# Optimization experiments

Measured on AMD Instinct MI355X. Metric: run time of the kernel, lower is better.

## Reference

```python
import jax, jax.numpy as jnp
from jax import lax
import numpy as np

D_MODEL = 1024
BATCH = 32
SEQ = 256
DEPTH = 2
DEC_BATCH = 2
DEC_SEQ = 1024
PAST_LEN = 256

GRID_W = 64
HEAD_DIM = 64
A_HEADS = 4
A_KV_HEADS = 2
B_HEADS = 6
B_KV_HEADS = 2
C_HEADS = 6
A_DIM = A_HEADS * HEAD_DIM
B_DIM = B_HEADS * HEAD_DIM
C_DIM = C_HEADS * HEAD_DIM
MIX_DIM = A_DIM + B_DIM + C_DIM
WINDOW = 128
Q_BLK = 128
W_RANK = 64
A_RANK = 64
G_RANK = 128
FF_DIM = -(-8 * D_MODEL // (3 * 256)) * 256
ROPE_THETA = 10000.0
ROPE_PAIRS_AXIS = HEAD_DIM // 4
NORM_EPS = 1e-6
GN_EPS = 64e-5
NEG_INF = -1e30
IN_SPLITS = (A_DIM, A_KV_HEADS * HEAD_DIM, A_KV_HEADS * HEAD_DIM,
             B_DIM, B_KV_HEADS * HEAD_DIM, B_KV_HEADS * HEAD_DIM,
             C_DIM, C_DIM, C_DIM, W_RANK, A_RANK, G_RANK)
IN_COLS = sum(IN_SPLITS)


def rms_norm(x, g):
    xf = x.astype(jnp.float32)
    y = xf * lax.rsqrt(jnp.mean(xf * xf, axis=-1, keepdims=True) + NORM_EPS)
    return y.astype(x.dtype) * g


def rope_2d(x):
    T = x.shape[1]
    rows = T // GRID_W
    f32 = jnp.float32
    row = jnp.repeat(jnp.arange(rows), GRID_W).astype(f32)
    col = (jnp.arange(T) % GRID_W).astype(f32)
    freqs = ROPE_THETA ** (-jnp.arange(ROPE_PAIRS_AXIS, dtype=f32) / ROPE_PAIRS_AXIS)
    ang = jnp.concatenate([row[:, None] * freqs, col[:, None] * freqs], axis=-1)[None, :, None, :]
    cos, sin = jnp.cos(ang), jnp.sin(ang)
    xf = x.astype(f32)
    half = HEAD_DIM // 2
    x1, x2 = xf[..., :half], xf[..., half:]
    return jnp.concatenate([x1 * cos - x2 * sin, x1 * sin + x2 * cos], axis=-1).astype(x.dtype)


def dense_attn(q, k, v, sink=None):
    B, T, Hq, D = q.shape
    Hkv = k.shape[2]
    G = Hq // Hkv
    nb = T // Q_BLK
    scale = D ** -0.5
    qb = jnp.moveaxis(q.reshape(B, nb, Q_BLK, Hkv, G, D), 1, 0)

    def one_block(qi):
        s = jnp.einsum('bqhgd,bshd->bhgqs', qi, k).astype(jnp.float32) * scale
        if sink is None:
            p = jax.nn.softmax(s, axis=-1)
        else:
            sl = jnp.broadcast_to(sink.astype(jnp.float32).reshape(Hkv, G)[None, :, :, None, None],
                                  s.shape[:-1] + (1,))
            p = jax.nn.softmax(jnp.concatenate([s, sl], axis=-1), axis=-1)[..., :-1]
        return jnp.einsum('bhgqs,bshd->bqhgd', p.astype(v.dtype), v)

    o = lax.map(one_block, qb)
    return jnp.moveaxis(o, 0, 1).reshape(B, T, Hq, D)


def window_attn(q, k, v, k_ctx, v_ctx, sink):
    B, T, Hq, D = q.shape
    Hkv = k.shape[2]
    G = Hq // Hkv
    nb = T // Q_BLK
    scale = D ** -0.5
    qb = q.reshape(B, nb, Q_BLK, Hkv, G, D)

    def band(t):
        tp = jnp.pad(t, ((0, 0), (Q_BLK, Q_BLK), (0, 0), (0, 0))).reshape(B, nb + 2, Q_BLK, Hkv, D)
        return jnp.concatenate([tp[:, :-2], tp[:, 1:-1], tp[:, 2:]], axis=2)

    kb, vb = band(k), band(v)
    blk = jnp.arange(nb)[:, None] * Q_BLK
    qpos = blk + jnp.arange(Q_BLK)[None, :]
    kpos = blk - Q_BLK + jnp.arange(3 * Q_BLK)[None, :]
    mask = ((jnp.abs(kpos[:, None, :] - qpos[:, :, None]) <= WINDOW)
            & (kpos[:, None, :] >= 0) & (kpos[:, None, :] < T))
    s_loc = jnp.einsum('bnqhgd,bnkhd->bnhgqk', qb, kb).astype(jnp.float32) * scale
    s_loc = jnp.where(mask[None, :, None, None], s_loc, NEG_INF)
    s_ctx = jnp.einsum('bnqhgd,bshd->bnhgqs', qb, k_ctx).astype(jnp.float32) * scale
    s_sink = jnp.broadcast_to(sink.astype(jnp.float32).reshape(Hkv, G)[None, None, :, :, None, None],
                              s_loc.shape[:-1] + (1,))
    p = jax.nn.softmax(jnp.concatenate([s_loc, s_ctx, s_sink], axis=-1), axis=-1)
    n_loc = 3 * Q_BLK
    n_ctx = k_ctx.shape[1]
    p_loc = p[..., :n_loc].astype(v.dtype)
    p_ctx = p[..., n_loc:n_loc + n_ctx].astype(v.dtype)
    o = (jnp.einsum('bnhgqk,bnkhd->bnqhgd', p_loc, vb)
         + jnp.einsum('bnhgqs,bshd->bnqhgd', p_ctx, v_ctx))
    return o.reshape(B, T, Hq, D)


def wkv_step(S, inp):
    r, w, k, v, a, b = inp
    sa = jnp.einsum('bhvk,bhk->bhv', S, a)
    S = S * w[:, :, None, :] + sa[..., None] * b[:, :, None, :] + v[..., None] * k[:, :, None, :]
    y = jnp.einsum('bhvk,bhk->bhv', S, r)
    return S, y


def rwkv_mix(r, k, v, xw, xa, xg, P, l, init_state):
    dtype = r.dtype
    f32 = jnp.float32
    B, T, _ = r.shape
    r, k, v, xw, xa, xg = (t.astype(f32) for t in (r, k, v, xw, xa, xg))

    def heads(t):
        return t.reshape(B, T, C_HEADS, HEAD_DIM)

    g = jax.nn.sigmoid(xg) @ P['c_g_up'][l].astype(f32)
    tw = jnp.tanh(xw)
    kk = heads(k * P['c_k_k'][l].astype(f32))
    kk = kk * lax.rsqrt(jnp.sum(kk * kk, axis=-1, keepdims=True) + 1e-12)
    rh, vh = heads(r), heads(v)
    r_k = P['c_r_k'][l].astype(f32)
    y_sum = jnp.zeros_like(rh)
    bonus = jnp.zeros_like(rh)
    finals = []
    for d in range(2):
        wlog = -jax.nn.softplus(-(P['c_w0'][l, d].astype(f32) + tw @ P['c_w_up'][l, d].astype(f32))) - 0.5
        decay = jnp.exp(-jnp.exp(wlog))
        a = jax.nn.sigmoid(P['c_a0'][l, d].astype(f32) + xa @ P['c_a_up'][l, d].astype(f32))
        kt = heads(k * (1.0 + (a - 1.0) * P['c_k_a'][l].astype(f32)))
        ah = heads(a)
        xs = tuple(jnp.moveaxis(t, 1, 0) for t in (rh, heads(decay), kt, vh, -kk, kk * ah))
        S_fin, y = lax.scan(wkv_step, init_state[:, d].astype(f32), xs, reverse=(d == 1))
        y_sum = y_sum + jnp.moveaxis(y, 0, 1)
        bonus = bonus + jnp.sum(rh * kt * r_k, axis=-1, keepdims=True) * vh
        finals.append(S_fin)
    mu = jnp.mean(y_sum, axis=-1, keepdims=True)
    var = jnp.mean(jnp.square(y_sum - mu), axis=-1, keepdims=True)
    yn = ((y_sum - mu) * lax.rsqrt(var + GN_EPS)).reshape(B, T, C_DIM)
    o = (yn * P['c_ln_w'][l].astype(f32) + P['c_ln_b'][l].astype(f32) + bonus.reshape(B, T, C_DIM)) * g
    return o.astype(dtype), jnp.stack(finals, axis=1)


def mixer(h, P, l, ctx_cache):
    B, T, _ = h.shape
    z = h @ P['w_in'][l]
    split_points = np.cumsum(IN_SPLITS)[:-1].tolist()
    aq, ak, av, bq, bk, bv, cr, ck, cv, cw, ca, cg = jnp.split(z, split_points, axis=-1)
    aq = aq.reshape(B, T, A_HEADS, HEAD_DIM)
    ak = ak.reshape(B, T, A_KV_HEADS, HEAD_DIM)
    av = av.reshape(B, T, A_KV_HEADS, HEAD_DIM)
    bq = rms_norm(bq.reshape(B, T, B_HEADS, HEAD_DIM), P['b_q_norm'][l])
    bk = rms_norm(bk.reshape(B, T, B_KV_HEADS, HEAD_DIM), P['b_k_norm'][l])
    bv = bv.reshape(B, T, B_KV_HEADS, HEAD_DIM)
    if ctx_cache is None:
        oa = dense_attn(aq, ak, av, P['a_sink'][l])
        ob = dense_attn(bq, bk, bv)
        init = jnp.zeros((B, 2, C_HEADS, HEAD_DIM, HEAD_DIM), jnp.float32)
        oc, st = rwkv_mix(cr, ck, cv, cw, ca, cg, P, l, init)
        cache = (ak, av, bk, bv, st)
    else:
        ka_c, va_c, kb_c, vb_c, st_c = ctx_cache
        oa = window_attn(rope_2d(aq), rope_2d(ak), av, ka_c, va_c, P['a_sink'][l])
        ob = dense_attn(rope_2d(bq),
                        jnp.concatenate([kb_c, rope_2d(bk)], axis=1),
                        jnp.concatenate([vb_c, bv], axis=1))
        oc, _ = rwkv_mix(cr, ck, cv, cw, ca, cg, P, l, st_c)
        cache = None
    o = jnp.concatenate([oa.reshape(B, T, A_DIM), ob.reshape(B, T, B_DIM), oc], axis=-1) @ P['w_out'][l]
    return o, cache


def trunk_layer(x, mod, P, l, ctx_cache):
    shift1, scale1, gate1, shift2, scale2, gate2 = jnp.split(mod, 6, axis=-1)
    h = rms_norm(x, P['norm_mix_pre'][l]) * (1.0 + scale1) + shift1
    o, cache = mixer(h, P, l, ctx_cache)
    x = x + gate1 * rms_norm(o, P['norm_mix_post'][l])
    h = rms_norm(x, P['norm_ffn_pre'][l]) * (1.0 + scale2) + shift2
    gu = h @ P['w_gu'][l]
    f = (jax.nn.silu(gu[..., :FF_DIM]) * gu[..., FF_DIM:]) @ P['w_down'][l]
    x = x + gate2 * rms_norm(f, P['norm_ffn_post'][l])
    return x, cache


def setup_inputs(seed: int = 0) -> dict:
    key = jax.random.key(seed)
    ks = iter(jax.random.split(key, 48))
    f32 = jnp.float32

    def nrm(shape, scale):
        return jax.random.normal(next(ks), shape, f32) * scale

    return {
        'x_prompt': nrm((BATCH, SEQ, D_MODEL), 1.0),
        'x_sample': nrm((DEC_BATCH, DEC_SEQ, D_MODEL), 1.0),
        'cache_a_k': nrm((DEC_BATCH, DEPTH, PAST_LEN, A_KV_HEADS, HEAD_DIM), 1.0),
        'cache_a_v': nrm((DEC_BATCH, DEPTH, PAST_LEN, A_KV_HEADS, HEAD_DIM), 1.0),
        'cache_b_k': nrm((DEC_BATCH, DEPTH, PAST_LEN, B_KV_HEADS, HEAD_DIM), 1.0),
        'cache_b_v': nrm((DEC_BATCH, DEPTH, PAST_LEN, B_KV_HEADS, HEAD_DIM), 1.0),
        'state_c': nrm((DEC_BATCH, DEPTH, 2, C_HEADS, HEAD_DIM, HEAD_DIM), 0.3),
        'c': nrm((DEC_BATCH, D_MODEL), 1.0),
        'c_ctx': nrm((D_MODEL,), 1.0),
        'w_mod': nrm((DEPTH, D_MODEL, 6 * D_MODEL), D_MODEL ** -0.5),
        'b_mod': nrm((DEPTH, 6 * D_MODEL), 0.02),
        'norm_mix_pre': 1.0 + nrm((DEPTH, D_MODEL), 0.05),
        'norm_mix_post': 1.0 + nrm((DEPTH, D_MODEL), 0.05),
        'norm_ffn_pre': 1.0 + nrm((DEPTH, D_MODEL), 0.05),
        'norm_ffn_post': 1.0 + nrm((DEPTH, D_MODEL), 0.05),
        'w_in': nrm((DEPTH, D_MODEL, IN_COLS), D_MODEL ** -0.5),
        'w_out': nrm((DEPTH, MIX_DIM, D_MODEL), MIX_DIM ** -0.5),
        'a_sink': nrm((DEPTH, A_HEADS), 0.5),
        'b_q_norm': 1.0 + nrm((DEPTH, HEAD_DIM), 0.05),
        'b_k_norm': 1.0 + nrm((DEPTH, HEAD_DIM), 0.05),
        'c_w0': jax.random.uniform(next(ks), (DEPTH, 2, C_DIM), f32, -5.0, 0.5),
        'c_w_up': nrm((DEPTH, 2, W_RANK, C_DIM), 0.1),
        'c_a0': nrm((DEPTH, 2, C_DIM), 0.1),
        'c_a_up': nrm((DEPTH, 2, A_RANK, C_DIM), 0.1),
        'c_g_up': nrm((DEPTH, G_RANK, C_DIM), G_RANK ** -0.5),
        'c_k_k': 0.85 + nrm((DEPTH, C_DIM), 0.05),
        'c_k_a': 1.0 + nrm((DEPTH, C_DIM), 0.05),
        'c_r_k': nrm((DEPTH, C_HEADS, HEAD_DIM), 0.1),
        'c_ln_w': 1.0 + nrm((DEPTH, C_DIM), 0.05),
        'c_ln_b': nrm((DEPTH, C_DIM), 0.02),
        'w_gu': nrm((DEPTH, D_MODEL, 2 * FF_DIM), D_MODEL ** -0.5),
        'w_down': nrm((DEPTH, FF_DIM, D_MODEL), FF_DIM ** -0.5),
    }


def reference(x_prompt, x_sample, cache_a_k, cache_a_v, cache_b_k, cache_b_v, state_c, c, c_ctx,
              w_mod, b_mod, norm_mix_pre, norm_mix_post, norm_ffn_pre, norm_ffn_post, w_in, w_out,
              a_sink, b_q_norm, b_k_norm, c_w0, c_w_up, c_a0, c_a_up, c_g_up, c_k_k, c_k_a, c_r_k,
# ... rest of the reference not shown
```

## Files before the change

### kernel.hip

```cpp
#include <hip/hip_runtime.h>
#include <hip/hip_bf16.h>
#include <hip/hip_cooperative_groups.h>
#include <cstdio>
#include <cstdint>
namespace cg = cooperative_groups;

typedef unsigned short bf16_t;
using bf16x8 = __attribute__((ext_vector_type(8))) short;
using f32x4 = __attribute__((ext_vector_type(4))) float;

#ifndef REP_GEMM
#define REP_GEMM 1
#endif
#ifndef REP_MIX
#define REP_MIX 1
#endif
#ifndef REP_P0
#define REP_P0 1
#endif
#ifndef REP_R0
#define REP_R0 1
#endif
#ifndef REP_BAR
#define REP_BAR 0
// ... 100 lines not shown
  return v;
}
template <int CTRL>
__device__ __forceinline__ float dppf(float x) {
  return __builtin_bit_cast(float, __builtin_amdgcn_mov_dpp(__builtin_bit_cast(int, x), CTRL, 0xf, 0xf, true));
}
constexpr int DPP_XOR1 = 0xB1, DPP_XOR2 = 0x4E, DPP_ROR4 = 0x124, DPP_ROR8 = 0x128;
__device__ __forceinline__ float row16_sum(float v) {
  v += dppf<DPP_XOR1>(v);
  v += dppf<DPP_XOR2>(v);
  v += dppf<DPP_ROR4>(v);
  v += dppf<DPP_ROR8>(v);
  return v;
}
__device__ __forceinline__ f32x4 mfma16(bf16x8 a, bf16x8 b, f32x4 c) {
  return __builtin_amdgcn_mfma_f32_16x16x32_bf16(a, b, c, 0, 0, 0);
}

__device__ __forceinline__ void transpose_tile(const float* __restrict__ src, int K, int N, bf16_t* __restrict__ dst,
                                               int tile, bool perm, float* lds) {
  const int nkt = K / 64, nnt = N / 64, per = nkt * nnt;
  const int lyr = tile / per, r = tile % per, kt = r / nnt, nt = r % nnt;
  src += (size_t)lyr * K * N;
  dst += (size_t)lyr * K * N;
  const int tid = opq_tid();
#pragma unroll
  for (int i = 0; i < 16; ++i) {
    const int row = (tid >> 6) + 4 * i;
    lds[row * 65 + (tid & 63)] = src[(size_t)(kt * 64 + row) * N + nt * 64 + (tid & 63)];
  }
  __syncthreads();
#pragma unroll
  for (int it = 0; it < 2; ++it) {
    const int idx = tid + it * 256, n = idx >> 3, kc = idx & 7;
    uint4 v;
    v.x = pk_bf16(lds[(kc * 8 + 0) * 65 + n], lds[(kc * 8 + 1) * 65 + n]);
    v.y = pk_bf16(lds[(kc * 8 + 2) * 65 + n], lds[(kc * 8 + 3) * 65 + n]);
    v.z = pk_bf16(lds[(kc * 8 + 4) * 65 + n], lds[(kc * 8 + 5) * 65 + n]);
    v.w = pk_bf16(lds[(kc * 8 + 6) * 65 + n], lds[(kc * 8 + 7) * 65 + n]);
    const int col = nt * 64 + n;
    int prow = col;
    if (perm) {
      if (col < FF) prow = (col >> 5) * 64 + (col & 31);
      else { const int c2 = col - FF; prow = (c2 >> 5) * 64 + 32 + (c2 & 31); }
    }
    *(uint4*)(dst + (size_t)prow * K + kt * 64 + kc * 8) = v;
  }
  __syncthreads();
}

__device__ __forceinline__ void gemv_item(const Params& p, int item, float* lds) {
  const int l = item / 192, n0 = (item % 192) * 32;
  const int tid = opq_tid();
  float* s_c = lds;
  float* red = lds + 3072;
  for (int i = tid; i < 3072; i += 256) {
    const int ci = i >> 10, k = i & 1023;
    const float x = (ci == 0) ? p.c_ctx[k] : p.c[(ci - 1) * 1024 + k];
    s_c[i] = x * sigmoidf_(x);
  }
  __syncthreads();
  const int kg = tid >> 5, col = tid & 31;
  const float* w = p.w_mod + (size_t)l * 1024 * 6144 + (size_t)(kg * 128) * 6144 + n0 + col;
  float a0 = 0.f, a1 = 0.f, a2 = 0.f;
#pragma unroll 32
  for (int k = 0; k < 128; ++k) {
    const float wv = __builtin_nontemporal_load(w + (size_t)k * 6144);
    a0 += s_c[kg * 128 + k] * wv;
    a1 += s_c[1024 + kg * 128 + k] * wv;
    a2 += s_c[2048 + kg * 128 + k] * wv;
  }
  red[(kg * 3 + 0) * 32 + col] = a0;
  red[(kg * 3 + 1) * 32 + col] = a1;
  red[(kg * 3 + 2) * 32 + col] = a2;
  __syncthreads();
  if (tid < 96) {
    const int ci = tid >> 5, cc = tid & 31;
    float sum = p.b_mod[l * 6144 + n0 + cc];
#pragma unroll
    for (int g = 0; g < 8; ++g) sum += red[(g * 3 + ci) * 32 + cc];
    ((float*)(p.ws + WS_MOD))[(l * 3 + ci) * 6144 + n0 + cc] = sum;
  }
  __syncthreads();
}

constexpr int WL_IN = 16 * 40, WL_OUT = 16 * 16, WL_GU = 16 * 88, WL_DN = 44 * 16, WL_UP = 2 * 6, WL_G = 2 * 6;
constexpr int WL_TOTAL = WL_IN + WL_OUT + WL_GU + WL_DN + 2 * WL_UP + WL_G;
__device__ __forceinline__ void weight_item(const Params& p, int layer, int r, float* lds) {
  if (r < WL_IN) { transpose_tile(p.w_in, 1024, IN_COLS, (bf16_t*)(p.ws + WS_WT_IN), layer * WL_IN + r, false, lds); return; }
  r -= WL_IN;
  if (r < WL_OUT) { transpose_tile(p.w_out, 1024, 1024, (bf16_t*)(p.ws + WS_WT_OUT), layer * WL_OUT + r, false, lds); return; }
  r -= WL_OUT;
  if (r < WL_GU) { transpose_tile(p.w_gu, 1024, GU, (bf16_t*)(p.ws + WS_WT_GU), layer * WL_GU + r, true, lds); return; }
  r -= WL_GU;
  if (r < WL_DN) { transpose_tile(p.w_down, FF, 1024, (bf16_t*)(p.ws + WS_WT_DN), layer * WL_DN + r, false, lds); return; }
  r -= WL_DN;
  if (r < WL_UP) { transpose_tile(p.c_w_up, 64, 384, (bf16_t*)(p.ws + WS_WUPT), layer * WL_UP + r, false, lds); return; }
  r -= WL_UP;
  if (r < WL_UP) { transpose_tile(p.c_a_up, 64, 384, (bf16_t*)(p.ws + WS_AUPT), layer * WL_UP + r, false, lds); return; }
  r -= WL_UP;
  transpose_tile(p.c_g_up, 128, 384, (bf16_t*)(p.ws + WS_GUPT), layer * WL_G + r, false, lds);
}

constexpr int P0_GEMV = 384;
constexpr int P0_ROPE = 128, P0_CACHE = 256;
constexpr int P0_TOTAL = P0_GEMV + WL_TOTAL + P0_ROPE + P0_CACHE;

__device__ __forceinline__ void phase0(const Params& p, unsigned char* smem) {
  float* lds = (float*)smem;
  const int tid = opq_tid();
  const int bid = opq_bid();
  if (bid == 0 && tid < 64) ((unsigned*)(p.ws + WS_CNT))[tid] = 0u;
  for (int it = bid; it < P0_TOTAL; it += gridDim.x) {
    int r = it;
    if (r < P0_GEMV) { gemv_item(p, r, lds); continue; }
    r -= P0_GEMV;
    if (r < WL_TOTAL) { weight_item(p, 0, r, lds); continue; }
    r -= WL_TOTAL;
    if (r < P0_ROPE) {
      const int idx = r * 256 + tid, t = idx >> 5, i = idx & 31, fi = i & 15;
      const float pos = (i < 16) ? (float)(t >> 6) : (float)(t & 63);
      const float freq = exp2f(-(float)fi * (13.287712379549449f / 16.f));
      float rev = pos * freq * 0.15915494309189535f;
      rev -= floorf(rev);
      float2 cs;
      cs.x = __builtin_amdgcn_cosf(rev);
      cs.y = __builtin_amdgcn_sinf(rev);
      ((float2*)(p.ws + WS_ROPE))[idx] = cs;
      continue;
    }
    r -= P0_ROPE;
    {
#pragma unroll
      for (int j = 0; j < 8; ++j) {
        const int idx = r * 2048 + j * 256 + tid;
        const int tensor = idx >> 17, e = idx & 131071;
        const float* src = tensor == 0 ? p.cache_a_k : tensor == 1 ? p.cache_a_v : tensor == 2 ? p.cache_b_k : p.cache_b_v;
        bf16_t* dst = (bf16_t*)(p.ws + (tensor == 0 ? WS_CKA : tensor == 1 ? WS_CVTA : tensor == 2 ? WS_CKB : WS_CVTB));
        int b, l, h, t, d;
        if ((tensor & 1) == 0) { d = e & 63; t = (e >> 6) & 255; h = (e >> 14) & 1; l = (e >> 15) & 1; b = e >> 16; }
        else { t = e & 255; d = (e >> 8) & 63; h = (e >> 14) & 1; l = (e >> 15) & 1; b = e >> 16; }
        dst[e] = f2bf(src[((((size_t)b * 2 + l) * 256 + t) * 2 + h) * 64 + d]);
      }
    }
  }
}

__device__ __forceinline__ void rpass(const Params& p, int mode, int l) {
  const int tid_ = opq_tid(); const int lane = tid_ & 63, wave = tid_ >> 6;
  const float* MOD = (const float*)(p.ws + WS_MOD);
  const bf16_t* O = (const bf16_t*)(p.ws + WS_DEC);
  float* X = p.out + OUT_X;
  bf16_t* H = (bf16_t*)(p.ws + WS_H);
  for (int row = opq_bid() * 4 + wave; row < MTOT; row += gridDim.x * 4) {
    const int ci = row < M_CTX ? 0 : 1 + ((row - M_CTX) >> 10);
    const float* xs;
    if (mode == 0 || (mode == 1 && l == 0)) xs = row < M_CTX ? p.x_prompt + (size_t)row * D : p.x_sample + (size_t)(row - M_CTX) * D;
    else xs = X + (size_t)row * D;
    float4 x[4];
#pragma unroll
    for (int j = 0; j < 4; ++j) x[j] = *(const float4*)(xs + j * 256 + lane * 4);
    if (mode != 0) {
      float4 o[4];
      float ss = 0.f;
#pragma unroll
      for (int j = 0; j < 4; ++j) {
        o[j] = cvt4(*(const uint2*)(O + (size_t)row * D + j * 256 + lane * 4));
        ss += o[j].x * o[j].x + o[j].y * o[j].y + o[j].z * o[j].z + o[j].w * o[j].w;
      }
      ss = wave_sum(ss);
      const float rs = __builtin_amdgcn_rsqf(ss * (1.f / D) + 1e-6f);
      const float* gate = MOD + (l * 3 + ci) * 6144 + (mode == 1 ? 2 : 5) * 1024;
      const float* gp = (mode == 1 ? p.norm_mix_post : p.norm_ffn_post) + l * D;
#pragma unroll
      for (int j = 0; j < 4; ++j) {
        const float4 g = *(const float4*)(gate + j * 256 + lane * 4);
        const float4 w = *(const float4*)(gp + j * 256 + lane * 4);
        x[j].x += g.x * (o[j].x * rs * w.x);
        x[j].y += g.y * (o[j].y * rs * w.y);
        x[j].z += g.z * (o[j].z * rs * w.z);
        x[j].w += g.w * (o[j].w * rs * w.w);
        *(float4*)(X + (size_t)row * D + j * 256 + lane * 4) = x[j];
      }
    }
    if (mode == 2 && l == 1) continue;
    const int nl = (mode == 2) ? l + 1 : l;
    float ss2 = 0.f;
#pragma unroll
    for (int j = 0; j < 4; ++j) ss2 += x[j].x * x[j].x + x[j].y * x[j].y + x[j].z * x[j].z + x[j].w * x[j].w;
    ss2 = wave_sum(ss2);
    const float rs2 = __builtin_amdgcn_rsqf(ss2 * (1.f / D) + 1e-6f);
    const float* gpre = (mode == 1 ? p.norm_ffn_pre : p.norm_mix_pre) + nl * D;
    const float* sc = MOD + (nl * 3 + ci) * 6144 + (mode == 1 ? 4 : 1) * 1024;
    const float* sh = MOD + (nl * 3 + ci) * 6144 + (mode == 1 ? 3 : 0) * 1024;
#pragma unroll
    for (int j = 0; j < 4; ++j) {
      const float4 g = *(const float4*)(gpre + j * 256 + lane * 4);
      const float4 s = *(const float4*)(sc + j * 256 + lane * 4);
      const float4 t = *(const float4*)(sh + j * 256 + lane * 4);
      const float h0 = x[j].x * rs2 * g.x * (1.f + s.x) + t.x;
      const float h1 = x[j].y * rs2 * g.y * (1.f + s.y) + t.y;
      const float h2 = x[j].z * rs2 * g.z * (1.f + s.z) + t.z;
      const float h3 = x[j].w * rs2 * g.w * (1.f + s.w) + t.w;
      uint2 v;
      v.x = pk_bf16(h0, h1);
      v.y = pk_bf16(h2, h3);
      *(uint2*)(H + (size_t)row * D + j * 256 + lane * 4) = v;
    }
  }
}

template <int FN>
__device__ __forceinline__ float xform(float t) {
  if (FN == 1) { const float e = __expf(2.f * t); return 1.f - 2.f * frcp(e + 1.f); }
  if (FN == 2) return sigmoidf_(t);
  return t;
}
__device__ __forceinline__ void epi_f32(const Params& p, f32x4 (&acc)[4][4], int rb, int cb, int lane) {
  const int fr = lane & 15, fq = lane >> 4;
  float* O = (float*)(p.ws + WS_DEC);
#pragma unroll
  for (int m = 0; m < 4; ++m)
#pragma unroll
    for (int n = 0; n < 4; ++n)
#pragma unroll
      for (int j = 0; j < 4; ++j) O[(size_t)(rb + m * 16 + fq * 4 + j) * D + cb + n * 16 + fr] = acc[m][n][j];
}

__device__ __forceinline__ void epi_gu(const Params& p, f32x4 (&acc)[4][4], int rb, int cb, int lane) {
  const int fr = lane & 15, fq = lane >> 4;
  bf16_t* ACT = (bf16_t*)(p.ws + WS_CZ);
  const int chunk = cb >> 6;
#pragma unroll
  for (int m = 0; m < 4; ++m)
#pragma unroll
    for (int n = 0; n < 2; ++n)
#pragma unroll
      for (int j = 0; j < 4; ++j) {
        const float g = acc[m][n][j], u = acc[m][n + 2][j];
        const float a = g * sigmoidf_(g) * u;
        ACT[(size_t)(rb + m * 16 + fq * 4 + j) * FF + chunk * 32 + n * 16 + fr] = f2bf(a);
      }
}

__device__ __forceinline__ void epi_in(const Params& p, int l, f32x4 (&acc)[4][4], int rb, int cb, int lane) {
  const int fr = lane & 15, fq = lane >> 4;
  const int cidx = cb >> 6;
  const bool lat = rb >= M_CTX;
  if (cidx >= 36) {
    bf16_t* PA = (bf16_t*)(p.ws + WS_PA);
    const int pc = cb - 2304;
#pragma unroll
    for (int m = 0; m < 4; ++m)
#pragma unroll
      for (int n = 0; n < 4; ++n)
#pragma unroll
        for (int j = 0; j < 4; ++j) {
          float t = acc[m][n][j];
          if (cidx == 36) t = xform<1>(t); else if (cidx >= 38) t = xform<2>(t);
          PA[(size_t)(rb + m * 16 + fq * 4 + j) * 256 + pc + n * 16 + fr] = f2bf(t);
        }
    return;
  }
  if (cidx >= 18) {
    float* CZ = (float*)(p.ws + WS_CZ);
    const int cc = cb - 1152;
#pragma unroll
    for (int m = 0; m < 4; ++m)
#pragma unroll
      for (int n = 0; n < 4; ++n)
#pragma unroll
        for (int j = 0; j < 4; ++j) CZ[(size_t)(rb + m * 16 + fq * 4 + j) * 1408 + cc + n * 16 + fr] = acc[m][n][j];
    return;
  }
  if (cidx >= 8 && cidx < 16) {
    const float* gw = (cidx < 14 ? p.b_q_norm : p.b_k_norm) + l * 64;
    float g[4];
#pragma unroll
    for (int n = 0; n < 4; ++n) g[n] = gw[n * 16 + fr];
#pragma unroll
    for (int m = 0; m < 4; ++m)
#pragma unroll
      for (int j = 0; j < 4; ++j) {
        float ss = 0.f;
#pragma unroll
        for (int n = 0; n < 4; ++n) ss += acc[m][n][j] * acc[m][n][j];
        ss = row16_sum(ss);
        const float rs = __builtin_amdgcn_rsqf(ss * (1.f / 64.f) + 1e-6f);
#pragma unroll
        for (int n = 0; n < 4; ++n) acc[m][n][j] *= rs * g[n];
      }
  }
  const bool isv = (cidx == 6 || cidx == 7 || cidx == 16 || cidx == 17);
  if (lat && !isv) {
    const float2* ROPE = (const float2*)(p.ws + WS_ROPE);
#pragma unroll
    for (int m = 0; m < 4; ++m)
#pragma unroll
      for (int j = 0; j < 4; ++j) {
        const int t = (rb + m * 16 + fq * 4 + j - M_CTX) & 1023;
        const float2 a0 = ROPE[t * 32 + fr], a1 = ROPE[t * 32 + 16 + fr];
        float x1 = acc[m][0][j], x2 = acc[m][2][j];
        acc[m][0][j] = x1 * a0.x - x2 * a0.y;
        acc[m][2][j] = x1 * a0.y + x2 * a0.x;
        x1 = acc[m][1][j]; x2 = acc[m][3][j];
        acc[m][1][j] = x1 * a1.x - x2 * a1.y;
        acc[m][3][j] = x1 * a1.y + x2 * a1.x;
      }
  }
  if (!isv) {
    bf16_t* QK = (bf16_t*)(p.ws + WS_QK);
    const int qc = (cidx < 6) ? cb : cb - 128;
#pragma unroll
    for (int m = 0; m < 4; ++m)
#pragma unroll
      for (int n = 0; n < 4; ++n)
#pragma unroll
        for (int j = 0; j < 4; ++j) QK[(size_t)(rb + m * 16 + fq * 4 + j) * 896 + qc + n * 16 + fr] = f2bf(acc[m][n][j]);
    if (!lat && (cidx == 4 || cidx == 5 || cidx == 14 || cidx == 15)) {
      float* dst = p.out + (cidx < 6 ? OUT_AK : OUT_BK);
      const int h = cidx & 1;
#pragma unroll
      for (int m = 0; m < 4; ++m)
#pragma unroll
        for (int n = 0; n < 4; ++n)
#pragma unroll
          for (int j = 0; j < 4; ++j) {
            const int row = rb + m * 16 + fq * 4 + j, b = row >> 8, t = row & 255;
            dst[((((size_t)b * 2 + l) * 256 + t) * 2 + h) * 64 + n * 16 + fr] = acc[m][n][j];
          }
    }
  } else {
    bf16_t* VT = (bf16_t*)(p.ws + WS_VT);
    const int vh = (cidx < 8) ? cidx - 6 : 2 + cidx - 16;
#pragma unroll
    for (int m = 0; m < 4; ++m)
#pragma unroll
      for (int n = 0; n < 4; ++n) {
        uint2 v;
        v.x = pk_bf16(acc[m][n][0], acc[m][n][1]);
        v.y = pk_bf16(acc[m][n][2], acc[m][n][3]);
        *(uint2*)(VT + ((size_t)(vh * 64 + n * 16 + fr)) * MTOT + rb + m * 16 + fq * 4) = v;
      }
    if (!lat) {
      float* dst = p.out + (cidx < 8 ? OUT_AV : OUT_BV);
      const int h = cidx & 1;
#pragma unroll
      for (int m = 0; m < 4; ++m)
#pragma unroll
        for (int n = 0; n < 4; ++n)
#pragma unroll
          for (int j = 0; j < 4; ++j) {
            const int row = rb + m * 16 + fq * 4 + j, b = row >> 8, t = row & 255;
            dst[((((size_t)b * 2 + l) * 256 + t) * 2 + h) * 64 + n * 16 + fr] = acc[m][n][j];
          }
    }
  }
}

template <int EPI>
__device__ __forceinline__ void gemm_phase(const Params& p, int l, const bf16_t* __restrict__ A, int lda,
                                           const bf16_t* __restrict__ Bt, int ldb, int N, int K, unsigned char* smem) {
  const int tid = opq_tid(), lane = tid & 63, wid = tid >> 6, wr = wid >> 1, wc = wid & 1, fr = lane & 15, fq = lane >> 4;
  const int bid = opq_bid();
  const int nN = N / 128, ntiles = (MTOT / 128) * nN;
  const int G = gridDim.x, per = G >> 3;
  const int srow = wid * 32 + (lane >> 3);
  const int sw = (fr >> 1) & 7;
  const int nk = K / 64;
  for (int base = 0; base < ntiles; base += G) {
    const int tile = base + (bid & 7) * per + (bid >> 3);
    if (tile >= ntiles) {
      if (EPI == 0 && l == 0) {
        const int nidle = base + G - ntiles;
        for (int it = tile - ntiles; it < WL_TOTAL; it += nidle) weight_item(p, 1, it, (float*)smem);
      }
      continue;
    }
    const int patch = tile >> 5, within = tile & 31, nPN = nN >> 2;
    const int mt = (patch / nPN) * 8 + (within >> 2), nt = (patch % nPN) * 4 + (within & 3);
    const int brow = mt * 128, bcol = nt * 128;
    f32x4 acc[4][4];
#pragma unroll
    for (int m = 0; m < 4; ++m)
#pragma unroll
      for (int n = 0; n < 4; ++n) acc[m][n] = (f32x4){0.f, 0.f, 0.f, 0.f};
    const bf16_t* ga = A + (size_t)(brow + srow) * lda;
    const bf16_t* gb = Bt + (size_t)(bcol + srow) * ldb;
#define GEMM_STAGE(bufi, kt_)                                                                                     \
  {                                                                                                               \
    unsigned char* sa_ = smem + (bufi) * 32768 + wid * 4096 + lane * 16;                                          \
    _Pragma("unroll") for (int i_ = 0; i_ < 4; ++i_) {                                                            \
      const int c_ = (lane & 7) ^ (((srow + i_ * 8) >> 1) & 7);                                                   \
      __builtin_amdgcn_global_load_lds((const unsigned*)(ga + (size_t)(i_ * 8) * lda + (kt_) * 64 + c_ * 8),      \
                                       (unsigned*)(sa_ + i_ * 1024), 16, 0, 0);                                   \
      __builtin_amdgcn_global_load_lds((const unsigned*)(gb + (size_t)(i_ * 8) * ldb + (kt_) * 64 + c_ * 8),      \
                                       (unsigned*)(sa_ + 16384 + i_ * 1024), 16, 0, 0);                           \
    }                                                                                                             \
  }
    __syncthreads();
    GEMM_STAGE(0, 0);
    for (int kt = 0; kt < nk; ++kt) {
      asm volatile("s_waitcnt vmcnt(0)" ::: "memory");
      __syncthreads();
      if (kt + 1 < nk) GEMM_STAGE((kt + 1) & 1, kt + 1);
      const unsigned char* sA = smem + (kt & 1) * 32768;
      const unsigned char* sB = sA + 16384;
#pragma unroll
      for (int s = 0; s < 2; ++s) {
        bf16x8 a[4], b[4];
        const int co = ((s * 4 + fq) ^ sw) << 4;
#pragma unroll
        for (int m = 0; m < 4; ++m) a[m] = *(const bf16x8*)(sA + (wr * 64 + m * 16 + fr) * 128 + co);
#pragma unroll
        for (int n = 0; n < 4; ++n) b[n] = *(const bf16x8*)(sB + (wc * 64 + n * 16 + fr) * 128 + co);
        __builtin_amdgcn_s_setprio(1);
#pragma unroll
        for (int m = 0; m < 4; ++m)
#pragma unroll
          for (int n = 0; n < 4; ++n) acc[m][n] = mfma16(a[m], b[n], acc[m][n]);
        __builtin_amdgcn_s_setprio(0);
      }
    }
    const int rb = brow + wr * 64, cb = bcol + wc * 64;
    if constexpr (EPI == 0) epi_in(p, l, acc, rb, cb, lane);
    else if constexpr (EPI == 1) epi_f32(p, acc, rb, cb, lane);
    else epi_gu(p, acc, rb, cb, lane);
  }
}

constexpr int G160_BUF = 36864;
__device__ __forceinline__ void gemm160_phase(const Params& p, const bf16_t* __restrict__ A, int lda,
                                              const bf16_t* __restrict__ Bt, int ldb, int K, unsigned char* smem) {
  const int tid = opq_tid(), lane = tid & 63, wid = tid >> 6, wr = wid >> 1, wc = wid & 1, fr = lane & 15, fq = lane >> 4;
  const int bid = opq_bid();
  constexpr int nN = 8, ntiles = 64 * nN;
  const int G = gridDim.x, per = G >> 3;
  const int sw = (fr >> 1) & 7;
  const int nk = K / 64;
  const int lrow = lane >> 3;
  bf16_t* O = (bf16_t*)(p.ws + WS_DEC);
  for (int base = 0; base < ntiles; base += G) {
    const int tile = base + (bid & 7) * per + (bid >> 3);
    if (tile >= ntiles) continue;
    const int mt = tile / nN, nt = tile % nN;
    const int brow = mt * 160, bcol = nt * 128;
    f32x4 acc[5][4];
#pragma unroll
    for (int m = 0; m < 5; ++m)
#pragma unroll
      for (int n = 0; n < 4; ++n) acc[m][n] = (f32x4){0.f, 0.f, 0.f, 0.f};
    const bf16_t* ga = A + (size_t)(brow + lrow) * lda;
    const bf16_t* gb = Bt + (size_t)(bcol + wid * 32 + lrow) * ldb;
#define GEMM160_STAGE(bufi, kt_)                                                                                  \
  {                                                                                                               \
    unsigned char* sb_ = smem + (bufi) * G160_BUF;                                                                \
    _Pragma("unroll") for (int i_ = 0; i_ < 5; ++i_) {                                                            \
      const int pc_ = wid + i_ * 4;                                                                               \
      const int c_ = (lane & 7) ^ (((pc_ * 8 + lrow) >> 1) & 7);                                                  \
      __builtin_amdgcn_global_load_lds((const unsigned*)(ga + (size_t)(pc_ * 8) * lda + (kt_) * 64 + c_ * 8),     \
                                       (unsigned*)(sb_ + pc_ * 1024 + lane * 16), 16, 0, 0);                      \
    }                                                                                                             \
    _Pragma("unroll") for (int i_ = 0; i_ < 4; ++i_) {                                                            \
      const int c_ = (lane & 7) ^ (((wid * 32 + i_ * 8 + lrow) >> 1) & 7);                                        \
      __builtin_amdgcn_global_load_lds((const unsigned*)(gb + (size_t)(i_ * 8) * ldb + (kt_) * 64 + c_ * 8),      \
                                       (unsigned*)(sb_ + 20480 + wid * 4096 + i_ * 1024 + lane * 16), 16, 0, 0);  \
    }                                                                                                             \
  }
    __syncthreads();
    GEMM160_STAGE(0, 0);
    for (int kt = 0; kt < nk; ++kt) {
      asm volatile("s_waitcnt vmcnt(0)" ::: "memory");
      __syncthreads();
      if (kt + 1 < nk) GEMM160_STAGE((kt + 1) & 1, kt + 1);
      const unsigned char* sA = smem + (kt & 1) * G160_BUF;
      const unsigned char* sB = sA + 20480;
#pragma unroll
      for (int s = 0; s < 2; ++s) {
        bf16x8 a[5], b[4];
        const int co = ((s * 4 + fq) ^ sw) << 4;
#pragma unroll
        for (int m = 0; m < 5; ++m) a[m] = *(const bf16x8*)(sA + (wr * 80 + m * 16 + fr) * 128 + co);
#pragma unroll
        for (int n = 0; n < 4; ++n) b[n] = *(const bf16x8*)(sB + (wc * 64 + n * 16 + fr) * 128 + co);
        __builtin_amdgcn_s_setprio(1);
#pragma unroll
        for (int m = 0; m < 5; ++m)
#pragma unroll
          for (int n = 0; n < 4; ++n) acc[m][n] = mfma16(a[m], b[n], acc[m][n]);
        __builtin_amdgcn_s_setprio(0);
      }
    }
#pragma unroll
    for (int m = 0; m < 5; ++m)
#pragma unroll
      for (int n = 0; n < 4; ++n)
#pragma unroll
        for (int j = 0; j < 4; ++j)
          O[(size_t)(brow + wr * 80 + m * 16 + fq * 4 + j) * D + bcol + wc * 64 + n * 16 + fr] = f2bf(acc[m][n][j]);
  }
}

template <int FN>
__device__ __forceinline__ bf16x8 ld_frag_f32(const float* src) {
  const float4 u = *(const float4*)src, v = *(const float4*)(src + 4);
  union { uint4 u4; bf16x8 v8; } r;
  r.u4.x = pk_bf16(xform<FN>(u.x), xform<FN>(u.y));
  r.u4.y = pk_bf16(xform<FN>(u.z), xform<FN>(u.w));
  r.u4.z = pk_bf16(xform<FN>(v.x), xform<FN>(v.y));
  r.u4.w = pk_bf16(xform<FN>(v.z), xform<FN>(v.w));
  return r.v8;
}

__device__ __forceinline__ void prep_phase(const Params& p, int l, unsigned char* smem) {
  const int tid = opq_tid(), lane = tid & 63, wid = tid >> 6, fr = lane & 15, fq = lane >> 4;
  const float* CZ = (const float*)(p.ws + WS_CZ);
  float* DEC = (float*)(p.ws + WS_DEC);
  bf16_t* KT = (bf16_t*)(p.ws + WS_KT);
  bf16_t* BB = (bf16_t*)(p.ws + WS_BB);
  bf16_t* KK = (bf16_t*)(p.ws + WS_KK);
  bf16_t* Gb = (bf16_t*)(p.ws + WS_G);
  float* BON = (float*)(p.ws + WS_BON);
  const bf16_t* WUPT = (const bf16_t*)(p.ws + WS_WUPT);
  const bf16_t* AUPT = (const bf16_t*)(p.ws + WS_AUPT);
  const bf16_t* GUPT = (const bf16_t*)(p.ws + WS_GUPT);
  const bf16_t* PA = (const bf16_t*)(p.ws + WS_PA);
  const int swz = (fr >> 1) & 7;
  for (int u = opq_bid(); u < 80 * 6; u += gridDim.x) {
    const int tile = u / 6, h = u % 6;
    __syncthreads();
    {
      uint4 tw_[4], tg_[4];
#pragma unroll
      for (int i = 0; i < 4; ++i) {
        const bf16_t* src = (i < 2 ? WUPT : AUPT) + ((unsigned)(l * 2 + (i & 1)) * 384 + h * 64) * 64;
        const int pc0 = tid, pc1 = tid + 256;
        const uint4 v0 = *(const uint4*)(src + (pc0 >> 3) * 64 + (pc0 & 7) * 8);
        const uint4 v1 = *(const uint4*)(src + (pc1 >> 3) * 64 + (pc1 & 7) * 8);
        tw_[i] = v0; tg_[i] = v1;
      }
#pragma unroll
      for (int i = 0; i < 4; ++i) {
        const int pc0 = tid, pc1 = tid + 256;
        *(uint4*)(smem + i * 8192 + (pc0 >> 3) * 128 + (((pc0 & 7) ^ (((pc0 >> 3) >> 1) & 7)) << 4)) = tw_[i];
        *(uint4*)(smem + i * 8192 + (pc1 >> 3) * 128 + (((pc1 & 7) ^ (((pc1 >> 3) >> 1) & 7)) << 4)) = tg_[i];
      }
#pragma unroll
      for (int i = 0; i < 4; ++i) {
        const int pc = tid + i * 256, col = pc >> 4, chn = pc & 15;
        const uint4 v = *(const uint4*)(GUPT + ((unsigned)l * 384 + h * 64 + col) * 128 + chn * 8);
        *(uint4*)(smem + 32768 + col * 256 + ((chn ^ (col & 15)) << 4)) = v;
      }
    }
    __syncthreads();
#pragma unroll 1
    for (int mb = 0; mb < 2; ++mb) {
      const int rb = tile * 128 + wid * 32 + mb * 16;
      const int arow = rb + fr;
      bf16x8 ftw[2], fxa[2];
#pragma unroll
      for (int ks = 0; ks < 2; ++ks) {
        ftw[ks] = *(const bf16x8*)(PA + (unsigned)arow * 256 + ks * 32 + fq * 8);
        fxa[ks] = *(const bf16x8*)(PA + (unsigned)arow * 256 + 64 + ks * 32 + fq * 8);
      }
      float kv[4][4], rv[4][4], kkn[4][4], bon[4];
      float kkw[4], kaw[4], rkw[4];
#pragma unroll
      for (int n = 0; n < 4; ++n) {
        kkw[n] = p.c_k_k[l * 384 + h * 64 + n * 16 + fr];
        kaw[n] = p.c_k_a[l * 384 + h * 64 + n * 16 + fr];
        rkw[n] = p.c_r_k[l * 384 + h * 64 + n * 16 + fr];
      }
#pragma unroll
      for (int j = 0; j < 4; ++j) {
        const int row = rb + fq * 4 + j;
        float ss = 0.f;
#pragma unroll
        for (int n = 0; n < 4; ++n) {
          kv[n][j] = CZ[(unsigned)row * 1408 + 384 + h * 64 + n * 16 + fr];
          rv[n][j] = CZ[(unsigned)row * 1408 + h * 64 + n * 16 + fr];
          kkn[n][j] = kv[n][j] * kkw[n];
          ss += kkn[n][j] * kkn[n][j];
        }
        ss = row16_sum(ss);
        const float rs = __builtin_amdgcn_rsqf(ss + 1e-12f);
#pragma unroll
        for (int n = 0; n < 4; ++n) {
          kkn[n][j] *= rs;
          KK[(unsigned)row * 384 + h * 64 + n * 16 + fr] = f2bf(kkn[n][j]);
        }
        bon[j] = 0.f;
      }
#pragma unroll 1
      for (int d = 0; d < 2; ++d) {
        f32x4 aw[4], aa[4];
#pragma unroll
        for (int n = 0; n < 4; ++n) {
          aw[n] = (f32x4){0.f, 0.f, 0.f, 0.f};
          aa[n] = (f32x4){0.f, 0.f, 0.f, 0.f};
          const int col = h * 64 + n * 16 + fr;
#pragma unroll
          for (int ks = 0; ks < 2; ++ks) {
            const bf16x8 bw = *(const bf16x8*)(smem + d * 8192 + (n * 16 + fr) * 128 + (((ks * 4 + fq) ^ swz) << 4));
            const bf16x8 ba = *(const bf16x8*)(smem + 16384 + d * 8192 + (n * 16 + fr) * 128 + (((ks * 4 + fq) ^ swz) << 4));
            aw[n] = mfma16(ftw[ks], bw, aw[n]);
            aa[n] = mfma16(fxa[ks], ba, aa[n]);
          }
        }
#pragma unroll
        for (int n = 0; n < 4; ++n) {
          const int col = h * 64 + n * 16 + fr;
          const float w0 = p.c_w0[(l * 2 + d) * 384 + col], a0 = p.c_a0[(l * 2 + d) * 384 + col];
#pragma unroll
          for (int j = 0; j < 4; ++j) {
            const int row = rb + fq * 4 + j;
            const float dec = __expf(-0.6065306597126334f * sigmoidf_(aw[n][j] + w0));
            const float a = sigmoidf_(aa[n][j] + a0);
            const float kt = kv[n][j] * (1.f + (a - 1.f) * kaw[n]);
            DEC[((unsigned)d * MTOT + row) * 384 + col] = dec;
            KT[((unsigned)d * MTOT + row) * 384 + col] = f2bf(kt);
            BB[((unsigned)d * MTOT + row) * 384 + col] = f2bf(kkn[n][j] * a);
            bon[j] += rv[n][j] * kt * rkw[n];
          }
        }
      }
#pragma unroll
      for (int j = 0; j < 4; ++j) {
        const float b = row16_sum(bon[j]);
        if (fr == 0) BON[(unsigned)(rb + fq * 4 + j) * 8 + h] = b;
      }
      f32x4 ag[4];
#pragma unroll
      for (int n = 0; n < 4; ++n) ag[n] = (f32x4){0.f, 0.f, 0.f, 0.f};
#pragma unroll
      for (int ks = 0; ks < 4; ++ks) {
        const bf16x8 fa = *(const bf16x8*)(PA + (unsigned)arow * 256 + 128 + ks * 32 + fq * 8);
#pragma unroll
        for (int n = 0; n < 4; ++n) {
          const int col = h * 64 + n * 16 + fr;
          const bf16x8 bg = *(const bf16x8*)(smem + 32768 + (n * 16 + fr) * 256 + (((ks * 4 + fq) ^ fr) << 4));
          ag[n] = mfma16(fa, bg, ag[n]);
        }
      }
#pragma unroll
      for (int n = 0; n < 4; ++n)
#pragma unroll
        for (int j = 0; j < 4; ++j) Gb[(unsigned)(rb + fq * 4 + j) * 384 + h * 64 + n * 16 + fr] = f2bf(ag[n][j]);
    }
  }
}


typedef float f32x2 __attribute__((ext_vector_type(2)));
__device__ __forceinline__ f32x2 fma2(f32x2 a, f32x2 b, f32x2 c) { return __builtin_elementwise_fma(a, b, c); }

struct ScanSrc { const float* DEC; const bf16_t* KT; const bf16_t* BB; const bf16_t* KK; const float* CZ; int row0, T, d, hoff, ls, lc; };
#define SCAN_DECL(P) float4 P##w, P##r, P##v; uint2 P##kt, P##kk, P##b;
#define SCAN_GLOAD(P, chunk)                                                         \
  {                                                                                  \
    int t_ = (chunk) * 16 + sc.ls;                                                   \
    if (sc.d) t_ = sc.T - 1 - t_;                                                    \
    const unsigned row_ = (unsigned)(sc.row0 + t_);                                  \
    P##w = *(const float4*)(sc.DEC + row_ * 384u + sc.hoff + sc.lc);                 \
    P##kt = *(const uint2*)(sc.KT + row_ * 384u + sc.hoff + sc.lc);                  \
    P##kk = *(const uint2*)(sc.KK + row_ * 384u + sc.hoff + sc.lc);                  \
    P##b = *(const uint2*)(sc.BB + row_ * 384u + sc.hoff + sc.lc);                   \
    P##r = *(const float4*)(sc.CZ + row_ * 1408u + sc.hoff + sc.lc);                 \
    P##v = *(const float4*)(sc.CZ + row_ * 1408u + 768 + sc.hoff + sc.lc);           \
  }
#define SCAN_LSTORE(P, b_)                                                           \
  {                                                                                  \
    float* dst_ = buf + (((b_) * 16 + sc.ls) * 6) * 64 + sc.lc;                      \
    const float4 kk_ = cvt4(P##kk);                                                  \
    *(float4*)(dst_) = P##w;                                                         \
    *(float4*)(dst_ + 64) = cvt4(P##kt);                                             \
    *(float4*)(dst_ + 128) = make_float4(-kk_.x, -kk_.y, -kk_.z, -kk_.w);           \
    *(float4*)(dst_ + 192) = cvt4(P##b);                                             \
    *(float4*)(dst_ + 256) = P##r;                                                   \
    *(float4*)(dst_ + 320) = P##v;                                                   \
  }

template <int R>
__device__ __forceinline__ void scan_chunk(f32x2 (&S)[R][2], const float* cbuf, int k0, int v0, int kq,
                                           bf16_t* Yhv, int row0, int T, int d, int ch) {
  const float* sb = cbuf + k0;
  const float* vb = cbuf + 320 + v0;
  float ykeep[R];
#pragma unroll
  for (int j = 0; j < R; ++j) ykeep[j] = 0.f;
  f32x4 cw, ckt, ca, cbv, cr;
  float cvv[R];
  cw = *(const f32x4*)(sb);
  ckt = *(const f32x4*)(sb + 64);
  ca = *(const f32x4*)(sb + 128);
  cbv = *(const f32x4*)(sb + 192);
  cr = *(const f32x4*)(sb + 256);
  if constexpr (R == 4) { const f32x4 t = *(const f32x4*)vb; cvv[0] = t.x; cvv[1] = t.y; cvv[2] = t.z; cvv[3] = t.w; }
  else {
#pragma unroll
    for (int j = 0; j < R; ++j) cvv[j] = vb[j];
  }
#pragma unroll
  for (int s = 0; s < 16; ++s) {
    f32x4 nw, nkt, na, nbv, nr;
    float nvv[R];
    if (s < 15) {
      nw = *(const f32x4*)(sb + (s + 1) * 384);
      nkt = *(const f32x4*)(sb + (s + 1) * 384 + 64);
      na = *(const f32x4*)(sb + (s + 1) * 384 + 128);
      nbv = *(const f32x4*)(sb + (s + 1) * 384 + 192);
      nr = *(const f32x4*)(sb + (s + 1) * 384 + 256);
      if constexpr (R == 4) { const f32x4 t = *(const f32x4*)(vb + (s + 1) * 384); nvv[0] = t.x; nvv[1] = t.y; nvv[2] = t.z; nvv[3] = t.w; }
      else {
#pragma unroll
        for (int j = 0; j < R; ++j) nvv[j] = vb[(s + 1) * 384 + j];
      }
    }
#pragma unroll
    for (int j = 0; j < R; ++j) {
      f32x2 acc = S[j][0] * ca.xy;
      acc = fma2(S[j][1], ca.zw, acc);
      float sa = acc.x + acc.y;
      sa += dppf<DPP_XOR1>(sa);
      sa += dppf<DPP_XOR2>(sa);
      sa += dppf<DPP_ROR4>(sa);
      sa += dppf<DPP_ROR8>(sa);
      const f32x2 sa2 = {sa, sa}, vv2 = {cvv[j], cvv[j]};
      S[j][0] = fma2(S[j][0], cw.xy, fma2(sa2, cbv.xy, vv2 * ckt.xy));
      S[j][1] = fma2(S[j][1], cw.zw, fma2(sa2, cbv.zw, vv2 * ckt.zw));
      f32x2 yacc = S[j][0] * cr.xy;
      yacc = fma2(S[j][1], cr.zw, yacc);
      float y = yacc.x + yacc.y;
      y += dppf<DPP_XOR1>(y);
      y += dppf<DPP_XOR2>(y);
      y += dppf<DPP_ROR4>(y);
      y += dppf<DPP_ROR8>(y);
      ykeep[j] = (kq == s) ? y : ykeep[j];
    }
    if (s < 15) {
      cw = nw; ckt = nkt; ca = na; cbv = nbv; cr = nr;
#pragma unroll
      for (int j = 0; j < R; ++j) cvv[j] = nvv[j];
    }
  }
  int t = ch * 16 + kq;
  if (d) t = T - 1 - t;
// ... 635 lines not shown
```

Before: 1.303 ms.

## Split GEMM tail into 64x64 subtiles, hoist row-pass modulation loads, unroll RWKV loops

```diff
diff --git a/kernel.hip b/kernel.hip
--- a/kernel.hip
+++ b/kernel.hip
@@ -276,8 +276,40 @@
   const bf16_t* O = (const bf16_t*)(p.ws + WS_DEC);
   float* X = p.out + OUT_X;
   bf16_t* H = (bf16_t*)(p.ws + WS_H);
-  for (int row = opq_bid() * 4 + wave; row < MTOT; row += gridDim.x * 4) {
+  const int nwaves = gridDim.x * 4, rpw = (MTOT + nwaves - 1) / nwaves;
+  const int gw_ = opq_bid() * 4 + wave;
+  const int rbeg = gw_ * rpw, rend = (rbeg + rpw < MTOT) ? rbeg + rpw : MTOT;
+  const bool has_next = !(mode == 2 && l == 1);
+  const int nl = (mode == 2) ? l + 1 : l;
+  float4 vgw[4], vgs[4], vsh[4];
+  int ci_cur = -1;
+  for (int row = rbeg; row < rend; ++row) {
     const int ci = row < M_CTX ? 0 : 1 + ((row - M_CTX) >> 10);
+    if (ci != ci_cur) {
+      ci_cur = ci;
+      if (mode != 0) {
+        const float* gate = MOD + (l * 3 + ci) * 6144 + (mode == 1 ? 2 : 5) * 1024;
+        const float* gp = (mode == 1 ? p.norm_mix_post : p.norm_ffn_post) + l * D;
+#pragma unroll
+        for (int j = 0; j < 4; ++j) {
+          const float4 g = *(const float4*)(gate + j * 256 + lane * 4);
+          const float4 w = *(const float4*)(gp + j * 256 + lane * 4);
+          vgw[j] = make_float4(g.x * w.x, g.y * w.y, g.z * w.z, g.w * w.w);
+        }
+      }
+      if (has_next) {
+        const float* gpre = (mode == 1 ? p.norm_ffn_pre : p.norm_mix_pre) + nl * D;
+        const float* sc = MOD + (nl * 3 + ci) * 6144 + (mode == 1 ? 4 : 1) * 1024;
+        const float* sh = MOD + (nl * 3 + ci) * 6144 + (mode == 1 ? 3 : 0) * 1024;
+#pragma unroll
+        for (int j = 0; j < 4; ++j) {
+          const float4 g = *(const float4*)(gpre + j * 256 + lane * 4);
+          const float4 s = *(const float4*)(sc + j * 256 + lane * 4);
+          vgs[j] = make_float4(g.x * (1.f + s.x), g.y * (1.f + s.y), g.z * (1.f + s.z), g.w * (1.f + s.w));
+          vsh[j] = *(const float4*)(sh + j * 256 + lane * 4);
+        }
+      }
+    }
     const float* xs;
     if (mode == 0 || (mode == 1 && l == 0)) xs = row < M_CTX ? p.x_prompt + (size_t)row * D : p.x_sample + (size_t)(row - M_CTX) * D;
     else xs = X + (size_t)row * D;
@@ -294,38 +326,27 @@
       }
       ss = wave_sum(ss);
       const float rs = __builtin_amdgcn_rsqf(ss * (1.f / D) + 1e-6f);
-      const float* gate = MOD + (l * 3 + ci) * 6144 + (mode == 1 ? 2 : 5) * 1024;
-      const float* gp = (mode == 1 ? p.norm_mix_post : p.norm_ffn_post) + l * D;
 #pragma unroll
       for (int j = 0; j < 4; ++j) {
-        const float4 g = *(const float4*)(gate + j * 256 + lane * 4);
-        const float4 w = *(const float4*)(gp + j * 256 + lane * 4);
-        x[j].x += g.x * (o[j].x * rs * w.x);
-        x[j].y += g.y * (o[j].y * rs * w.y);
-        x[j].z += g.z * (o[j].z * rs * w.z);
-        x[j].w += g.w * (o[j].w * rs * w.w);
+        x[j].x += vgw[j].x * (o[j].x * rs);
+        x[j].y += vgw[j].y * (o[j].y * rs);
+        x[j].z += vgw[j].z * (o[j].z * rs);
+        x[j].w += vgw[j].w * (o[j].w * rs);
         *(float4*)(X + (size_t)row * D + j * 256 + lane * 4) = x[j];
       }
     }
-    if (mode == 2 && l == 1) continue;
-    const int nl = (mode == 2) ? l + 1 : l;
+    if (!has_next) continue;
     float ss2 = 0.f;
 #pragma unroll
     for (int j = 0; j < 4; ++j) ss2 += x[j].x * x[j].x + x[j].y * x[j].y + x[j].z * x[j].z + x[j].w * x[j].w;
     ss2 = wave_sum(ss2);
     const float rs2 = __builtin_amdgcn_rsqf(ss2 * (1.f / D) + 1e-6f);
-    const float* gpre = (mode == 1 ? p.norm_ffn_pre : p.norm_mix_pre) + nl * D;
-    const float* sc = MOD + (nl * 3 + ci) * 6144 + (mode == 1 ? 4 : 1) * 1024;
-    const float* sh = MOD + (nl * 3 + ci) * 6144 + (mode == 1 ? 3 : 0) * 1024;
 #pragma unroll
     for (int j = 0; j < 4; ++j) {
-      const float4 g = *(const float4*)(gpre + j * 256 + lane * 4);
-      const float4 s = *(const float4*)(sc + j * 256 + lane * 4);
-      const float4 t = *(const float4*)(sh + j * 256 + lane * 4);
-      const float h0 = x[j].x * rs2 * g.x * (1.f + s.x) + t.x;
-      const float h1 = x[j].y * rs2 * g.y * (1.f + s.y) + t.y;
-      const float h2 = x[j].z * rs2 * g.z * (1.f + s.z) + t.z;
-      const float h3 = x[j].w * rs2 * g.w * (1.f + s.w) + t.w;
+      const float h0 = x[j].x * rs2 * vgs[j].x + vsh[j].x;
+      const float h1 = x[j].y * rs2 * vgs[j].y + vsh[j].y;
+      const float h2 = x[j].z * rs2 * vgs[j].z + vsh[j].z;
+      const float h3 = x[j].w * rs2 * vgs[j].w + vsh[j].w;
       uint2 v;
       v.x = pk_bf16(h0, h1);
       v.y = pk_bf16(h2, h3);
@@ -367,7 +388,8 @@
       }
 }
 
-__device__ __forceinline__ void epi_in(const Params& p, int l, f32x4 (&acc)[4][4], int rb, int cb, int lane) {
+template <int MB>
+__device__ __forceinline__ void epi_in(const Params& p, int l, f32x4 (&acc)[MB][4], int rb, int cb, int lane) {
   const int fr = lane & 15, fq = lane >> 4;
   const int cidx = cb >> 6;
   const bool lat = rb >= M_CTX;
@@ -375,7 +397,7 @@
     bf16_t* PA = (bf16_t*)(p.ws + WS_PA);
     const int pc = cb - 2304;
 #pragma unroll
-    for (int m = 0; m < 4; ++m)
+    for (int m = 0; m < MB; ++m)
 #pragma unroll
       for (int n = 0; n < 4; ++n)
 #pragma unroll
@@ -390,7 +412,7 @@
     float* CZ = (float*)(p.ws + WS_CZ);
     const int cc = cb - 1152;
 #pragma unroll
-    for (int m = 0; m < 4; ++m)
+    for (int m = 0; m < MB; ++m)
 #pragma unroll
       for (int n = 0; n < 4; ++n)
 #pragma unroll
@@ -403,7 +425,7 @@
 #pragma unroll
     for (int n = 0; n < 4; ++n) g[n] = gw[n * 16 + fr];
 #pragma unroll
-    for (int m = 0; m < 4; ++m)
+    for (int m = 0; m < MB; ++m)
 #pragma unroll
       for (int j = 0; j < 4; ++j) {
         float ss = 0.f;
@@ -419,7 +441,7 @@
   if (lat && !isv) {
     const float2* ROPE = (const float2*)(p.ws + WS_ROPE);
 #pragma unroll
-    for (int m = 0; m < 4; ++m)
+    for (int m = 0; m < MB; ++m)
 #pragma unroll
       for (int j = 0; j < 4; ++j) {
         const int t = (rb + m * 16 + fq * 4 + j - M_CTX) & 1023;
@@ -436,7 +458,7 @@
     bf16_t* QK = (bf16_t*)(p.ws + WS_QK);
     const int qc = (cidx < 6) ? cb : cb - 128;
 #pragma unroll
-    for (int m = 0; m < 4; ++m)
+    for (int m = 0; m < MB; ++m)
 #pragma unroll
       for (int n = 0; n < 4; ++n)
 #pragma unroll
@@ -445,7 +467,7 @@
       float* dst = p.out + (cidx < 6 ? OUT_AK : OUT_BK);
       const int h = cidx & 1;
 #pragma unroll
-      for (int m = 0; m < 4; ++m)
+      for (int m = 0; m < MB; ++m)
 #pragma unroll
         for (int n = 0; n < 4; ++n)
 #pragma unroll
@@ -458,7 +480,7 @@
     bf16_t* VT = (bf16_t*)(p.ws + WS_VT);
     const int vh = (cidx < 8) ? cidx - 6 : 2 + cidx - 16;
 #pragma unroll
-    for (int m = 0; m < 4; ++m)
+    for (int m = 0; m < MB; ++m)
 #pragma unroll
       for (int n = 0; n < 4; ++n) {
         uint2 v;
@@ -470,7 +492,7 @@
       float* dst = p.out + (cidx < 8 ? OUT_AV : OUT_BV);
       const int h = cidx & 1;
 #pragma unroll
-      for (int m = 0; m < 4; ++m)
+      for (int m = 0; m < MB; ++m)
 #pragma unroll
         for (int n = 0; n < 4; ++n)
 #pragma unroll
@@ -480,6 +502,50 @@
           }
     }
   }
+}
+
+__device__ __forceinline__ void gemm64_tile(const Params& p, int l, const bf16_t* __restrict__ A, int lda,
+                                            const bf16_t* __restrict__ Bt, int ldb, int K, int brow, int bcol, unsigned char* smem) {
+  const int tid = opq_tid(), lane = tid & 63, wid = tid >> 6, fr = lane & 15, fq = lane >> 4;
+  const int sw = (fr >> 1) & 7;
+  const int nk = K / 64;
+  const int lrow = lane >> 3;
+  f32x4 acc[1][4];
+#pragma unroll
+  for (int n = 0; n < 4; ++n) acc[0][n] = (f32x4){0.f, 0.f, 0.f, 0.f};
+  const bf16_t* ga = A + (size_t)(brow + wid * 16 + lrow) * lda;
+  const bf16_t* gb = Bt + (size_t)(bcol + wid * 16 + lrow) * ldb;
+#define GEMM64_STAGE(bufi, kt_)                                                                                   \
+  {                                                                                                               \
+    unsigned char* sb_ = smem + (bufi) * 16384 + wid * 2048 + lane * 16;                                          \
+    _Pragma("unroll") for (int i_ = 0; i_ < 2; ++i_) {                                                            \
+      const int c_ = (lane & 7) ^ (((wid * 16 + i_ * 8 + lrow) >> 1) & 7);                                        \
+      __builtin_amdgcn_global_load_lds((const unsigned*)(ga + (size_t)(i_ * 8) * lda + (kt_) * 64 + c_ * 8),      \
+                                       (unsigned*)(sb_ + i_ * 1024), 16, 0, 0);                                   \
+      __builtin_amdgcn_global_load_lds((const unsigned*)(gb + (size_t)(i_ * 8) * ldb + (kt_) * 64 + c_ * 8),      \
+                                       (unsigned*)(sb_ + 8192 + i_ * 1024), 16, 0, 0);                            \
+    }                                                                                                             \
+  }
+  __syncthreads();
+  GEMM64_STAGE(0, 0);
+  for (int kt = 0; kt < nk; ++kt) {
+    asm volatile("s_waitcnt vmcnt(0)" ::: "memory");
+    __syncthreads();
+    if (kt + 1 < nk) GEMM64_STAGE((kt + 1) & 1, kt + 1);
+    const unsigned char* sA = smem + (kt & 1) * 16384;
+    const unsigned char* sB = sA + 8192;
+#pragma unroll
+    for (int s = 0; s < 2; ++s) {
+      const int co = ((s * 4 + fq) ^ sw) << 4;
+      const bf16x8 a = *(const bf16x8*)(sA + (wid * 16 + fr) * 128 + co);
+#pragma unroll
+      for (int n = 0; n < 4; ++n) {
+        const bf16x8 b = *(const bf16x8*)(sB + (n * 16 + fr) * 128 + co);
+        acc[0][n] = mfma16(a, b, acc[0][n]);
+      }
+    }
+  }
+  epi_in<1>(p, l, acc, brow + wid * 16, bcol, lane);
 }
 
 template <int EPI>
@@ -494,6 +560,21 @@
   const int nk = K / 64;
   for (int base = 0; base < ntiles; base += G) {
     const int tile = base + (bid & 7) * per + (bid >> 3);
+    if (EPI == 0 && base + G > ntiles && (ntiles - base) * 4 <= G) {
+      const int sub = tile - base, nsub = (ntiles - base) * 4;
+      if (sub < nsub) {
+        const int t128 = base + (sub >> 2), q = sub & 3;
+        const int patch = t128 >> 5, within = t128 & 31, nPN = nN >> 2;
+        const int mt = (patch / nPN) * 8 + (within >> 2), nt = (patch % nPN) * 4 + (within & 3);
+        gemm64_tile(p, l, A, lda, Bt, ldb, K, mt * 128 + (q >> 1) * 64, nt * 128 + (q & 1) * 64, smem);
+      }
+      if (l == 0) {
+        const int nidle = G - nsub;
+        if (nidle == 0) { for (int it = sub; it < WL_TOTAL; it += G) weight_item(p, 1, it, (float*)smem); }
+        else if (sub >= nsub) { for (int it = sub - nsub; it < WL_TOTAL; it += nidle) weight_item(p, 1, it, (float*)smem); }
+      }
+      continue;
+    }
     if (tile >= ntiles) {
       if (EPI == 0 && l == 0) {
         const int nidle = base + G - ntiles;
@@ -547,7 +628,7 @@
       }
     }
     const int rb = brow + wr * 64, cb = bcol + wc * 64;
-    if constexpr (EPI == 0) epi_in(p, l, acc, rb, cb, lane);
+    if constexpr (EPI == 0) epi_in<4>(p, l, acc, rb, cb, lane);
     else if constexpr (EPI == 1) epi_f32(p, acc, rb, cb, lane);
     else epi_gu(p, acc, rb, cb, lane);
   }
@@ -677,7 +758,7 @@
       }
     }
     __syncthreads();
-#pragma unroll 1
+#pragma unroll
     for (int mb = 0; mb < 2; ++mb) {
       const int rb = tile * 128 + wid * 32 + mb * 16;
       const int arow = rb + fr;
@@ -715,7 +796,7 @@
         }
         bon[j] = 0.f;
       }
-#pragma unroll 1
+#pragma unroll
       for (int d = 0; d < 2; ++d) {
         f32x4 aw[4], aa[4];
 #pragma unroll
```

Result: no change. 1.288 ms (-1.1%).
